# Kernel tuning notes

Measured on AMD Instinct MI355X. Metric: run time of the kernel, lower is better.

## Reference

```python
"""Hybrid decoder trunk: DEPTH layers, each = pre-RMSNorm -> three parallel causal token mixers
(stick-breaking attention, MoBA block-sparse attention, LongNet-style dilated sliding-window attention)
fed by one combined input projection, each branch projected to D_MODEL, merged with per-channel sigmoid
gates (Griffin-style), one output projection, residual; then pre-RMSNorm -> SwiGLU FFN, residual.

Inputs:  x (BATCH, SEQ, D_MODEL) float32 plus per-layer stacked parameters (leading DEPTH axis) and one
T5 relative-position bias table (N_BUCKETS, H_B + H_C) shared by all layers.
Output:  (BATCH, SEQ, D_MODEL).
"""
import math
import jax, jax.numpy as jnp
from jax import lax

D_MODEL = 2048
BATCH = 4
SEQ = 4096
DEPTH = 2

HEAD_DIM = 128
H_A = 4
H_B = 6
H_C = 6
N_HEADS = H_A + H_B + H_C
H_SOFT = H_B + H_C
MIX_WIDTH = N_HEADS * HEAD_DIM
N_BRANCH = 3
D_FF = -(-(8 * D_MODEL) // (3 * 256)) * 256
Q_BLOCK = 128
MOBA_BLOCK = 256
MOBA_TOPK = 3
MOBA_Q_CHUNK = 32
DILATIONS = ((128, 1), (512, 4), (2048, 16))
BAND_BLOCK = 128
N_BUCKETS = 32
MAX_DISTANCE = 2048
RMS_EPS = 1e-6
NEG_INF = -1e30


def rmsnorm(x, g):
    xf = x.astype(jnp.float32)
    y = xf * lax.rsqrt(jnp.mean(xf * xf, axis=-1, keepdims=True) + RMS_EPS)
    return (y * g.astype(jnp.float32)).astype(x.dtype)


def t5_bucket(dist):
    max_exact = N_BUCKETS // 2
    d = jnp.maximum(dist, 0)
    df = jnp.maximum(d, 1).astype(jnp.float32)
    large = max_exact + (jnp.log(df / max_exact) / math.log(MAX_DISTANCE / max_exact)
                         * (N_BUCKETS - max_exact)).astype(jnp.int32)
    large = jnp.minimum(large, N_BUCKETS - 1)
    return jnp.where(d < max_exact, d, large)


def stick_breaking_attention(q, k, v):
    B, H, S, hd = q.shape
    scale = hd ** -0.5
    kpos = jnp.arange(S)

    def block(i):
        t0 = i * Q_BLOCK
        qb = lax.dynamic_slice_in_dim(q, t0, Q_BLOCK, axis=2)
        z = jnp.einsum('bhqd,bhkd->bhqk', qb, k).astype(jnp.float32) * scale
        qpos = t0 + jnp.arange(Q_BLOCK)
        past = kpos[None, :] < qpos[:, None]
        log_beta = jax.nn.log_sigmoid(z)
        log_1mb = jnp.where(past, jax.nn.log_sigmoid(-z), 0.0)
        after = lax.cumsum(log_1mb, axis=3, reverse=True) - log_1mb
        w = jnp.where(past, jnp.exp(log_beta + after), 0.0)
        return jnp.einsum('bhqk,bhkd->bhqd', w.astype(v.dtype), v)

    out = lax.map(block, jnp.arange(S // Q_BLOCK))
    return jnp.moveaxis(out, 0, 2).reshape(B, H, S, hd)


def moba_attention(q, k, v, bias_table):
    B, H, S, hd = q.shape
    nb = -(-S // MOBA_BLOCK)
    s_pad = nb * MOBA_BLOCK
    pad = ((0, 0), (0, 0), (0, s_pad - S), (0, 0))
    kp, vp = jnp.pad(k, pad), jnp.pad(v, pad)
    kblk = kp.reshape(B, H, nb, MOBA_BLOCK, hd)
    vblk = vp.reshape(B, H, nb, MOBA_BLOCK, hd)
    scale = hd ** -0.5
    bias_hb = bias_table.T.astype(jnp.float32)
    n_sel = min(MOBA_TOPK, nb - 1)
    own_blk = jnp.arange(S) // MOBA_BLOCK
    if n_sel > 0:
        kmean = jnp.mean(kblk, axis=3)
        gate = jnp.einsum('bhsd,bhnd->bhsn', q, kmean).astype(jnp.float32)
        fully_past = jnp.arange(nb)[None, :] < own_blk[:, None]
        gate = jnp.where(fully_past, gate, NEG_INF)
        _, sel = lax.top_k(gate, n_sel)
        sel_ok = sel < own_blk[:, None]
    b_idx = jnp.arange(B)[:, None, None, None]
    h_idx = jnp.arange(H)[None, :, None, None]
    in_blk = jnp.arange(MOBA_BLOCK)

    def chunk(i):
        t0 = i * MOBA_Q_CHUNK
        qc = lax.dynamic_slice_in_dim(q, t0, MOBA_Q_CHUNK, axis=2)
        tq = t0 + jnp.arange(MOBA_Q_CHUNK)
        b0 = (t0 // MOBA_BLOCK) * MOBA_BLOCK
        k_own = lax.dynamic_slice_in_dim(kp, b0, MOBA_BLOCK, axis=2)
        v_own = lax.dynamic_slice_in_dim(vp, b0, MOBA_BLOCK, axis=2)
        dist = tq[:, None] - (b0 + in_blk)[None, :]
        l_own = jnp.einsum('bhqd,bhkd->bhqk', qc, k_own).astype(jnp.float32) * scale
        l_own = jnp.where(dist >= 0, l_own + bias_hb[:, t5_bucket(dist)], NEG_INF)
        if n_sel == 0:
            p = jax.nn.softmax(l_own, axis=-1).astype(v.dtype)
            return jnp.einsum('bhqk,bhkd->bhqd', p, v_own)
        sc = lax.dynamic_slice_in_dim(sel, t0, MOBA_Q_CHUNK, axis=2)
        ok = lax.dynamic_slice_in_dim(sel_ok, t0, MOBA_Q_CHUNK, axis=2)
        k_sel = kblk[b_idx, h_idx, sc]
        v_sel = vblk[b_idx, h_idx, sc]
        dist_sel = tq[:, None, None] - (sc[..., None] * MOBA_BLOCK + in_blk)
        l_sel = jnp.einsum('bhqd,bhqnkd->bhqnk', qc, k_sel).astype(jnp.float32) * scale
        l_sel = l_sel + bias_hb[h_idx[..., None], t5_bucket(dist_sel)]
        n_past = n_sel * MOBA_BLOCK
        l_sel = jnp.where(ok[..., None], l_sel, NEG_INF).reshape(B, H, MOBA_Q_CHUNK, n_past)
        p = jax.nn.softmax(jnp.concatenate([l_sel, l_own], axis=-1), axis=-1).astype(v.dtype)
        o = jnp.einsum('bhqk,bhqkd->bhqd', p[..., :n_past],
                       v_sel.reshape(B, H, MOBA_Q_CHUNK, n_past, hd))
        return o + jnp.einsum('bhqk,bhkd->bhqd', p[..., n_past:], v_own)

    out = lax.map(chunk, jnp.arange(S // MOBA_Q_CHUNK))
    return jnp.moveaxis(out, 0, 2).reshape(B, H, S, hd)


def dilated_attention(q, k, v, bias_table):
    B, H, S, hd = q.shape
    scale = hd ** -0.5
    bb = BAND_BLOCK
    qi = jnp.arange(bb)[:, None]
    kj = jnp.arange(2 * bb)[None, :]
    delta = qi + bb - kj
    outs, lses = [], []
    for window, r in DILATIONS:
        span = window // r
        L = S // r
        nb = -(-L // bb)
        Lp = nb * bb

        def to_sub(t):
            t = t.reshape(B, H, L, r, hd).swapaxes(2, 3)
            return jnp.pad(t, ((0, 0), (0, 0), (0, 0), (0, Lp - L), (0, 0)))

        def band(t):
            t = jnp.pad(to_sub(t), ((0, 0), (0, 0), (0, 0), (bb, 0), (0, 0))).reshape(B, H, r, nb + 1, bb, hd)
            return jnp.concatenate([t[:, :, :, :-1], t[:, :, :, 1:]], axis=4)

        qs = to_sub(q).reshape(B, H, r, nb, bb, hd)
        kb, vb = band(k), band(v)
        key_idx = (jnp.arange(nb)[:, None, None] - 1) * bb + kj[None]
        mask = (delta >= 0) & (delta <= span) & (key_idx >= 0)
        bias = jnp.transpose(bias_table[t5_bucket(delta * r)], (2, 0, 1)).astype(jnp.float32)
        logits = jnp.einsum('bhrnqd,bhrnkd->bhrnqk', qs, kb).astype(jnp.float32) * scale
        logits = jnp.where(mask, logits + bias[:, None, None], NEG_INF)
        m = jnp.max(logits, axis=-1, keepdims=True)
        p = jnp.exp(logits - m)
        den = jnp.sum(p, axis=-1, keepdims=True)
        o = jnp.einsum('bhrnqk,bhrnkd->bhrnqd', (p / den).astype(v.dtype), vb)
        lse = (m + jnp.log(den))[..., 0]

        def from_sub(t):
            t = t.reshape((B, H, r, Lp) + t.shape[5:])[:, :, :, :L]
            return jnp.swapaxes(t, 2, 3).reshape((B, H, S) + t.shape[4:])

        outs.append(from_sub(o))
        lses.append(from_sub(lse))
    w = jax.nn.softmax(jnp.stack(lses, axis=0), axis=0)
    return jnp.einsum('gbhs,gbhsd->bhsd', w.astype(v.dtype), jnp.stack(outs, axis=0))


def hybrid_layer(x, g_mix, w_in, q_gain, k_gain, w_branch, w_out, g_ffn, w_gu, w_down, rel_bias):
    B, S, _ = x.shape
    h = rmsnorm(x, g_mix)
    proj = h @ w_in
    qkv = proj[..., :3 * MIX_WIDTH].reshape(B, S, 3, N_HEADS, HEAD_DIM)
    qkv = jnp.transpose(qkv, (2, 0, 3, 1, 4))
    q, k, v = qkv[0], qkv[1], qkv[2]
    gates = jax.nn.sigmoid(proj[..., 3 * MIX_WIDTH:].astype(jnp.float32)).astype(x.dtype)
    gates = gates.reshape(B, S, N_BRANCH, D_MODEL)

    o_a = stick_breaking_attention(q[:, :H_A], k[:, :H_A], v[:, :H_A])
    qn = rmsnorm(q[:, H_A:], q_gain[:, None, :])
    kn = rmsnorm(k[:, H_A:], k_gain[:, None, :])
    o_b = moba_attention(qn[:, :H_B], kn[:, :H_B], v[:, H_A:H_A + H_B], rel_bias[:, :H_B])
    o_c = dilated_attention(qn[:, H_B:], kn[:, H_B:], v[:, H_A + H_B:], rel_bias[:, H_B:])

    def flat(o):
        return jnp.transpose(o, (0, 2, 1, 3)).reshape(B, S, -1)

    ea, eb = H_A * HEAD_DIM, (H_A + H_B) * HEAD_DIM
    merged = (gates[:, :, 0] * (flat(o_a) @ w_branch[:ea])
              + gates[:, :, 1] * (flat(o_b) @ w_branch[ea:eb])
              + gates[:, :, 2] * (flat(o_c) @ w_branch[eb:]))
    x = x + merged @ w_out

    h2 = rmsnorm(x, g_ffn)
    gu = h2 @ w_gu
    x = x + (jax.nn.silu(gu[..., :D_FF]) * gu[..., D_FF:]) @ w_down
    return x


def setup_inputs(seed: int = 0) -> dict:
    key = jax.random.key(seed)
    ks = jax.random.split(key, 11)

    def nrm(k, shape, s):
        return jax.random.normal(k, shape, jnp.float32) * s

    return {
        'x': nrm(ks[0], (BATCH, SEQ, D_MODEL), 1.0),
        'g_mix': 1.0 + nrm(ks[1], (DEPTH, D_MODEL), 0.02),
        'w_in': nrm(ks[2], (DEPTH, D_MODEL, 3 * MIX_WIDTH + N_BRANCH * D_MODEL), D_MODEL ** -0.5),
        'q_gain': 1.0 + nrm(ks[3], (DEPTH, H_SOFT, HEAD_DIM), 0.02),
        'k_gain': 1.0 + nrm(ks[4], (DEPTH, H_SOFT, HEAD_DIM), 0.02),
        'w_branch': nrm(ks[5], (DEPTH, MIX_WIDTH, D_MODEL), (MIX_WIDTH / N_BRANCH) ** -0.5),
        'w_out': nrm(ks[6], (DEPTH, D_MODEL, D_MODEL), D_MODEL ** -0.5),
        'g_ffn': 1.0 + nrm(ks[7], (DEPTH, D_MODEL), 0.02),
        'w_gu': nrm(ks[8], (DEPTH, D_MODEL, 2 * D_FF), D_MODEL ** -0.5),
        'w_down': nrm(ks[9], (DEPTH, D_FF, D_MODEL), D_FF ** -0.5),
        'rel_bias': nrm(ks[10], (N_BUCKETS, H_SOFT), 0.5),
    }


def reference(x, g_mix, w_in, q_gain, k_gain, w_branch, w_out, g_ffn, w_gu, w_down, rel_bias):
    for l in range(DEPTH):
        x = hybrid_layer(x, g_mix[l], w_in[l], q_gain[l], k_gain[l], w_branch[l], w_out[l],
                         g_ffn[l], w_gu[l], w_down[l], rel_bias)
    return x
```

## Files before the change

### kernel.hip

```cpp
#include <hip/hip_runtime.h>
#include <hip/hip_cooperative_groups.h>
#include <cstdio>
#include <cstdint>
namespace cg = cooperative_groups;

#ifndef MK_DUP_PRO
#define MK_DUP_PRO 1
#define MK_DUP_BIG 1
#define MK_DUP_BR 1
#define MK_DUP_ATT 1
#define MK_DUP_SYNC 1
#endif
#ifndef MK_PH_END
#define MK_PH_END 15
#endif
#ifndef MK_COOP
#define MK_COOP 1
#endif

namespace pg8 {
#define PG8_LAS __attribute__((address_space(3)))
typedef unsigned short bf16_t;
typedef short bf16x8 __attribute__((ext_vector_type(8)));
typedef float f32x4 __attribute__((ext_vector_type(4)));
typedef unsigned u32x4 __attribute__((ext_vector_type(4)));
typedef unsigned u32x2 __attribute__((ext_vector_type(2)));
constexpr int BM = 256, BK = 64, HALF = 128, HTB = HALF * BK * 2, STAGE_BYTES = 8 * HTB, NXCD = 8, WGM = 8;

__host__ __device__ __forceinline__ int lds_byte(int r, int c) { const int st = (r >> 4) * 2 + (c >> 5), rr = r & 15, cc = c & 31, ob = rr * 64 + cc * 2; return st * 1024 + (ob ^ (((ob >> 9) & 1) << 5)); }
__host__ __device__ __forceinline__ void stage_rc(int b, int& R, int& C) { const int st = b / 1024, sb = b % 1024, swz = sb ^ (((sb >> 9) & 1) << 5); R = (st >> 1) * 16 + swz / 64; C = (st & 1) * 32 + (swz % 64) / 2; }
__host__ __device__ __forceinline__ int perm32(int rho) { const int n = rho >> 4, i = rho & 15; return 8 * (i >> 2) + 4 * n + (i & 3); }

struct Unit { int pm, pn; };
struct Gemm { const bf16_t* A; const bf16_t* Bt; int lda, ldb, M, N, K; };

struct StaticOrder {
    int nM, nN, nwg, G, c;
    __host__ __device__ void init(int M, int N, int G_, int c_) { nM = M / BM; nN = N / BM; nwg = nM * nN; G = G_; c = c_; }
    __host__ __device__ bool next(int i, Unit& u) const {
        const int L = i * G + c; if (L >= nwg) return false;
        int wgid = L; { const int q = nwg / NXCD, r = nwg % NXCD, xcd = wgid % NXCD, off = wgid / NXCD; wgid = (xcd < r ? xcd * (q + 1) : r * (q + 1) + (xcd - r) * q) + off; }
        const int nig = WGM * nN, gid = wgid / nig, fm = gid * WGM, gsz = (nM - fm) < WGM ? (nM - fm) : WGM;
        u.pm = fm + ((wgid % nig) % gsz); u.pn = (wgid % nig) / gsz; return true;
    }
};

typedef float f32x2c_t __attribute__((ext_vector_type(2))); typedef __bf16 bf16x2c_t __attribute__((ext_vector_type(2)));
__device__ __forceinline__ unsigned cvt_pk_bf16(float lo, float hi) { f32x2c_t v = {lo, hi}; bf16x2c_t b = __builtin_convertvector(v, bf16x2c_t); return __builtin_bit_cast(unsigned, b); }
__device__ __forceinline__ float bf_lo(unsigned w) { return __uint_as_float(w << 16); }
__device__ __forceinline__ float bf_hi(unsigned w) { return __uint_as_float(w & 0xffff0000u); }
__device__ __forceinline__ float sigmoidf_(float v) { return __builtin_amdgcn_rcpf(1.0f + __builtin_amdgcn_exp2f(v * -1.4426950408889634f)); }


struct EpiIn {
    static constexpr bool PERM = true;
    bf16_t* qkv; bf16_t* gates; const float* ss;
    __device__ __forceinline__ void operator()(const f32x4 (&acc)[2][2][4][2], const Unit& u, int wr, int wc, int fr, int fq) const {
        const int row0 = u.pm * BM + wr * 64 + fr; const bool isg = u.pn >= 24;
        bf16_t* base = isg ? gates : qkv; const int col0 = (isg ? u.pn - 24 : u.pn) * BM + wc * 32 + 8 * fq;
        float ssv[2][4];
#pragma unroll
        for (int ai = 0; ai < 2; ++ai)
#pragma unroll
            for (int m = 0; m < 4; ++m) ssv[ai][m] = ss[row0 + ai * HALF + m * 16];
#pragma unroll
        for (int ai = 0; ai < 2; ++ai)
#pragma unroll
            for (int m = 0; m < 4; ++m) { const int row = row0 + ai * HALF + m * 16; const float rs = rsqrtf(ssv[ai][m] * (1.0f / 2048.0f) + 1e-6f);
                bf16_t* rowp = base + (size_t)row * 6144 + col0;
#pragma unroll
                for (int bj = 0; bj < 2; ++bj) { f32x4 v0 = acc[ai][bj][m][0] * rs, v1 = acc[ai][bj][m][1] * rs;
                    if (isg) { v0 = (f32x4){sigmoidf_(v0[0]), sigmoidf_(v0[1]), sigmoidf_(v0[2]), sigmoidf_(v0[3])}; v1 = (f32x4){sigmoidf_(v1[0]), sigmoidf_(v1[1]), sigmoidf_(v1[2]), sigmoidf_(v1[3])}; }
                    u32x4 w; w.x = cvt_pk_bf16(v0[0], v0[1]); w.y = cvt_pk_bf16(v0[2], v0[3]); w.z = cvt_pk_bf16(v1[0], v1[1]); w.w = cvt_pk_bf16(v1[2], v1[3]);
                    *(u32x4*)(rowp + bj * HALF) = w; } }
    }
};
struct EpiGU {
    static constexpr bool PERM = true;
    bf16_t* act; const float* ss;
    __device__ __forceinline__ void operator()(const f32x4 (&acc)[2][2][4][2], const Unit& u, int wr, int wc, int fr, int fq) const {
        const int row0 = u.pm * BM + wr * 64 + fr; const int col0 = u.pn * HALF + wc * 32 + 8 * fq;
        float ssv[2][4];
#pragma unroll
        for (int ai = 0; ai < 2; ++ai)
#pragma unroll
            for (int m = 0; m < 4; ++m) ssv[ai][m] = ss[row0 + ai * HALF + m * 16];
#pragma unroll
        for (int ai = 0; ai < 2; ++ai)
#pragma unroll
            for (int m = 0; m < 4; ++m) { const int row = row0 + ai * HALF + m * 16; const float rs = rsqrtf(ssv[ai][m] * (1.0f / 2048.0f) + 1e-6f);
                float r[8];
#pragma unroll
                for (int n = 0; n < 2; ++n)
#pragma unroll
                    for (int e = 0; e < 4; ++e) { const float g = acc[ai][0][m][n][e] * rs, up = acc[ai][1][m][n][e] * rs; r[n * 4 + e] = g * sigmoidf_(g) * up; }
                u32x4 w; w.x = cvt_pk_bf16(r[0], r[1]); w.y = cvt_pk_bf16(r[2], r[3]); w.z = cvt_pk_bf16(r[4], r[5]); w.w = cvt_pk_bf16(r[6], r[7]);
                *(u32x4*)(act + (size_t)row * 5632 + col0) = w; }
    }
};
struct EpiBranch {
    static constexpr bool PERM = true;
    bf16_t* merged; const bf16_t* gates; int gcol; int first;
    __device__ __forceinline__ void operator()(const f32x4 (&acc)[2][2][4][2], const Unit& u, int wr, int wc, int fr, int fq) const {
        const int row0 = u.pm * BM + wr * 64 + fr; const int col0 = u.pn * BM + wc * 32 + 8 * fq;
#pragma unroll
        for (int aq = 0; aq < 4; ++aq) { const int ai = aq >> 1, m0 = 2 * (aq & 1);
            u32x4 gw[2][2], pw[2][2];
#pragma unroll
            for (int mm = 0; mm < 2; ++mm)
#pragma unroll
                for (int bj = 0; bj < 2; ++bj) { const int row = row0 + ai * HALF + (m0 + mm) * 16, col = col0 + bj * HALF;
                    gw[mm][bj] = *(const u32x4*)(gates + (size_t)row * 6144 + gcol + col);
                    pw[mm][bj] = first ? (u32x4){0u, 0u, 0u, 0u} : *(const u32x4*)(merged + (size_t)row * 6144 + col); }
#pragma unroll
            for (int mm = 0; mm < 2; ++mm)
#pragma unroll
                for (int bj = 0; bj < 2; ++bj) { const int m = m0 + mm; const int row = row0 + ai * HALF + m * 16, col = col0 + bj * HALF;
                    const u32x4 g_ = gw[mm][bj], p_ = pw[mm][bj]; float r[8];
                    r[0] = bf_lo(g_.x) * acc[ai][bj][m][0][0] + bf_lo(p_.x); r[1] = bf_hi(g_.x) * acc[ai][bj][m][0][1] + bf_hi(p_.x);
                    r[2] = bf_lo(g_.y) * acc[ai][bj][m][0][2] + bf_lo(p_.y); r[3] = bf_hi(g_.y) * acc[ai][bj][m][0][3] + bf_hi(p_.y);
                    r[4] = bf_lo(g_.z) * acc[ai][bj][m][1][0] + bf_lo(p_.z); r[5] = bf_hi(g_.z) * acc[ai][bj][m][1][1] + bf_hi(p_.z);
                    r[6] = bf_lo(g_.w) * acc[ai][bj][m][1][2] + bf_lo(p_.w); r[7] = bf_hi(g_.w) * acc[ai][bj][m][1][3] + bf_hi(p_.w);
                    u32x4 w; w.x = cvt_pk_bf16(r[0], r[1]); w.y = cvt_pk_bf16(r[2], r[3]); w.z = cvt_pk_bf16(r[4], r[5]); w.w = cvt_pk_bf16(r[6], r[7]);
                    *(u32x4*)(merged + (size_t)row * 6144 + col) = w; }
            asm volatile("" ::: "memory");
        }
    }
};
struct EpiResid {
    static constexpr bool PERM = true;
    const float* base; float* out; bf16_t* xb; float* ss;
    __device__ __forceinline__ void operator()(const f32x4 (&acc)[2][2][4][2], const Unit& u, int wr, int wc, int fr, int fq) const {
        const int row0 = u.pm * BM + wr * 64 + fr; const int col0 = u.pn * BM + wc * 32 + 8 * fq;
#pragma unroll
        for (int aq = 0; aq < 4; ++aq) { const int ai = aq >> 1, m0 = 2 * (aq & 1);
            f32x4 bv[2][2][2];
#pragma unroll
            for (int mm = 0; mm < 2; ++mm)
#pragma unroll
                for (int bj = 0; bj < 2; ++bj) { const size_t off = (size_t)(row0 + ai * HALF + (m0 + mm) * 16) * 2048 + col0 + bj * HALF;
                    bv[mm][bj][0] = *(const f32x4*)(base + off); bv[mm][bj][1] = *(const f32x4*)(base + off + 4); }
#pragma unroll
            for (int mm = 0; mm < 2; ++mm) { const int m = m0 + mm; const int row = row0 + ai * HALF + m * 16; float sq = 0.f;
#pragma unroll
                for (int bj = 0; bj < 2; ++bj) { const size_t off = (size_t)row * 2048 + col0 + bj * HALF;
                    const f32x4 o0 = bv[mm][bj][0] + acc[ai][bj][m][0], o1 = bv[mm][bj][1] + acc[ai][bj][m][1];
                    *(f32x4*)(out + off) = o0; *(f32x4*)(out + off + 4) = o1;
                    sq += (o0[0] * o0[0] + o0[1] * o0[1]) + (o0[2] * o0[2] + o0[3] * o0[3]) + (o1[0] * o1[0] + o1[1] * o1[1]) + (o1[2] * o1[2] + o1[3] * o1[3]);
                    if (xb) { u32x4 w; w.x = cvt_pk_bf16(o0[0], o0[1]); w.y = cvt_pk_bf16(o0[2], o0[3]); w.z = cvt_pk_bf16(o1[0], o1[1]); w.w = cvt_pk_bf16(o1[2], o1[3]); *(u32x4*)(xb + off) = w; } }
                if (ss) { sq += __shfl_xor(sq, 16); sq += __shfl_xor(sq, 32); if (fq == 0) atomicAdd(ss + row, sq); } }
            asm volatile("" ::: "memory");
        }
    }
};

template <class Epi, class Sched>
__device__ __forceinline__ void gemm_phase(PG8_LAS unsigned char* lds, const Gemm g, const Sched& S, const Epi& E, const int tid) {
// ... 20 lines not shown
#define PG8_WAIT_L(n) asm volatile("s_waitcnt lgkmcnt(" #n ")" ::: "memory")
#define PG8_BAR __builtin_amdgcn_s_barrier()
#define PG8_SCHED __builtin_amdgcn_sched_barrier(0)
    Unit cur, nxt; int ui = 0;
    if (!S.next(0, cur)) return;
    f32x4 acc[2][2][4][2];
#pragma unroll
    for (int a = 0; a < 2; ++a)
#pragma unroll
        for (int b = 0; b < 2; ++b)
#pragma unroll
            for (int m = 0; m < 4; ++m)
#pragma unroll
                for (int n = 0; n < 2; ++n) acc[a][b][m][n] = (f32x4){0.f, 0.f, 0.f, 0.f};
    bf16x8 At[4][2], B0[2][2], B1[2][2];
    const char* cA = (const char*)g.A + (size_t)cur.pm * tstepA; const char* cB = (const char*)g.Bt + (size_t)cur.pn * tstepB;
    PG8_STAGE(PG8_SB(0, 0), cB, voffB); PG8_STAGE(PG8_SB(0, 1), cB + hstepB, voffB); PG8_STAGE(PG8_SA(0, 0), cA, voffA); PG8_STAGE(PG8_SA(0, 1), cA + hstepA, voffA);
    if (wr == 1) PG8_BAR;
    PG8_WAIT_V(2); PG8_BAR;
    PG8_STAGE(PG8_SB(1, 0), cB + kstep, voffB); PG8_STAGE(PG8_SA(1, 0), cA + kstep, voffA); PG8_STAGE(PG8_SB(1, 1), cB + hstepB + kstep, voffB);
    PG8_WAIT_V(6); PG8_BAR;
    for (;;) {
        const bool has_next = S.next(ui + 1, nxt);
        const char* nA = has_next ? (const char*)g.A + (size_t)nxt.pm * tstepA : cA; const char* nB = has_next ? (const char*)g.Bt + (size_t)nxt.pn * tstepB : cB;
        for (int t = 0; t < nt; t += 2) {
            const bool last = (t == nt - 2);
            const char* a1 = cA + (size_t)(t + 1) * kstep;
            const char* a2 = last ? nA : cA + (size_t)(t + 2) * kstep; const char* b2 = last ? nB : cB + (size_t)(t + 2) * kstep;
            const char* a3 = a2 + kstep; const char* b3 = b2 + kstep;
            PG8_LDB(B0, 0, 0); PG8_LDB(B1, 0, 1); PG8_SCHED; PG8_LDA(At, 0, 0); PG8_STAGE(PG8_SA(1, 1), a1 + hstepA, voffA);
            PG8_WAIT_V(8); PG8_WAIT_L(0); PG8_BAR; PG8_MMA(0, 0, At, B0); PG8_MMA(0, 1, At, B1); PG8_BAR; PG8_SCHED;
            PG8_LDA(At, 0, 1); PG8_STAGE(PG8_SB(0, 0), b2, voffB); PG8_STAGE(PG8_SB(0, 1), b2 + hstepB, voffB); PG8_STAGE(PG8_SA(0, 0), a2, voffA);
            PG8_WAIT_V(8); PG8_WAIT_L(0); PG8_BAR; PG8_MMA(1, 0, At, B0); PG8_MMA(1, 1, At, B1); PG8_BAR; PG8_SCHED;
            PG8_LDB(B0, 1, 0); PG8_LDB(B1, 1, 1); PG8_SCHED; PG8_LDA(At, 1, 0); PG8_STAGE(PG8_SA(0, 1), a2 + hstepA, voffA);
            PG8_WAIT_V(8); PG8_WAIT_L(0); PG8_BAR; PG8_MMA(0, 0, At, B0); PG8_MMA(0, 1, At, B1); PG8_BAR; PG8_SCHED;
            PG8_LDA(At, 1, 1); PG8_STAGE(PG8_SB(1, 0), b3, voffB); PG8_STAGE(PG8_SB(1, 1), b3 + hstepB, voffB); PG8_STAGE(PG8_SA(1, 0), a3, voffA);
            PG8_WAIT_V(8); PG8_WAIT_L(0); PG8_BAR; PG8_MMA(1, 0, At, B0); PG8_MMA(1, 1, At, B1); PG8_BAR; PG8_SCHED;
        }
        if (wr == 0) PG8_BAR;
        E(acc, cur, wr, wc, fr, fq);
        if (!has_next) break;
#pragma unroll
        for (int a = 0; a < 2; ++a)
#pragma unroll
            for (int b = 0; b < 2; ++b)
#pragma unroll
                for (int m = 0; m < 4; ++m)
#pragma unroll
                    for (int n = 0; n < 2; ++n) acc[a][b][m][n] = (f32x4){0.f, 0.f, 0.f, 0.f};
        cur = nxt; cA = nA; cB = nB; ++ui;
        if (wr == 1) PG8_BAR;
    }
    PG8_WAIT_V(0);
    PG8_BAR;
#undef PG8_SA
#undef PG8_SB
#undef PG8_STAGE
#undef PG8_LDA
#undef PG8_LDB
#undef PG8_MMA
#undef PG8_WAIT_V
#undef PG8_WAIT_L
#undef PG8_BAR
#undef PG8_SCHED
}
}

#define GAS __attribute__((address_space(1)))
#define LAS __attribute__((address_space(3)))
typedef unsigned short bf16_t;
typedef short bf16x8 __attribute__((ext_vector_type(8)));
typedef short s16x4 __attribute__((ext_vector_type(4)));
typedef float f32x4 __attribute__((ext_vector_type(4)));
typedef float f32x16 __attribute__((ext_vector_type(16)));
typedef unsigned u32x4 __attribute__((ext_vector_type(4)));
typedef unsigned u32x2 __attribute__((ext_vector_type(2)));

constexpr int DM = 2048, BATCH = 4, SEQ = 4096, M = BATCH * SEQ, DFF = 5632, NIN = 12288, NGU = 11264, QKVP = 6144;
constexpr int NWAVES = 8, NTHR = 512;
constexpr size_t MiB = 1u << 20;
constexpr size_t WS_CTR = 0, WS_SS = 64 * 1024, WS_LUT = 512 * 1024, WS_KM = 1 * MiB;
constexpr size_t WS_WIN = 4 * MiB, WS_WBR = 100 * MiB, WS_WOUT = 116 * MiB, WS_WGU = 132 * MiB, WS_WDN = 220 * MiB;
constexpr size_t WS_XB = 264 * MiB, WS_QKV = 328 * MiB, WS_GATES = 520 * MiB, WS_END = 712 * MiB;
constexpr int LDS_BYTES = 132096;
constexpr int ATT_V_OFF = 0, ATT_LUT_OFF = 65536, ATT_KM_OFF = 81920, MISC_OFF = 131072;

struct Args {
    const float* x; const float* g_mix; const float* w_in; const float* q_gain; const float* k_gain; const float* w_branch; const float* w_out;
    const float* g_ffn; const float* w_gu; const float* w_down; const float* rel_bias;
    float* out; unsigned char* ws; int ph_lo, ph_hi;
};

__device__ __forceinline__ unsigned f2bf(float f) { unsigned u = __builtin_bit_cast(unsigned, f); return (u + 0x7fffu + ((u >> 16) & 1u)) >> 16; }
__device__ __forceinline__ unsigned pk2(float lo, float hi) { return pg8::cvt_pk_bf16(lo, hi); }
__device__ __forceinline__ float wave_sum(float v) {
#pragma unroll
    for (int o = 1; o < 64; o <<= 1) v += __shfl_xor(v, o);
    return v;
}

template <bool GU>
__device__ __forceinline__ void transpose_item(const float* W, const float* gk, int K, int N, bf16_t* WT, LAS float* scr, int item, int lane) {
    const int nblk = N / 32, kb = item / nblk, nb = item % nblk, k0 = 64 * kb, n0 = 32 * nb;
    float v[32];
#pragma unroll
    for (int i = 0; i < 32; ++i) v[i] = W[(size_t)(k0 + 2 * i + (lane >> 5)) * N + n0 + (lane & 31)];
#pragma unroll
    for (int i = 0; i < 32; ++i) { const int kk = 2 * i + (lane >> 5); if (gk) v[i] *= gk[k0 + kk]; scr[kk * 33 + (lane & 31)] = v[i]; }
    asm volatile("s_waitcnt lgkmcnt(0)" ::: "memory");
    const int c = lane & 7;
#pragma unroll
    for (int j = 0; j < 4; ++j) { const int n = (lane >> 3) + 8 * j; const LAS float* s = scr + (8 * c) * 33 + n;
        u32x4 o; o.x = pk2(s[0 * 33], s[1 * 33]); o.y = pk2(s[2 * 33], s[3 * 33]); o.z = pk2(s[4 * 33], s[5 * 33]); o.w = pk2(s[6 * 33], s[7 * 33]);
        int col = n0 + n, drow;
        if (GU) { const int half = col >= DFF ? 1 : 0, jj = col - half * DFF; drow = 256 * (jj >> 7) + 128 * half + (jj & 127); } else drow = col;
        *(u32x4*)(WT + (size_t)drow * K + k0 + 8 * c) = o; }
    asm volatile("s_waitcnt lgkmcnt(0)" ::: "memory");
}

__device__ __forceinline__ void phase_prologue(const Args& a, LAS unsigned char* lds, int tid, int lane, int wave) {
    unsigned char* ws = a.ws;
    LAS float* scr = (LAS float*)(lds + wave * 16384);
    int NGW = gridDim.x * NWAVES; asm volatile("" : "+s"(NGW));
    const int gw = blockIdx.x * NWAVES + wave;
    constexpr int I_IN = (DM / 64) * (NIN / 32), I_BR = (DM / 64) * (DM / 32), I_OUT = I_BR, I_GU = (DM / 64) * (NGU / 32), I_DN = (DFF / 64) * (DM / 32);
    constexpr int I_LAYER = I_IN + I_BR + I_OUT + I_GU + I_DN;
    for (int it = gw; it < 2 * I_LAYER; it += NGW) {
        const int l = it / I_LAYER; int r = it % I_LAYER;
        if (r < I_IN) { transpose_item<false>(a.w_in + (size_t)l * DM * NIN, a.g_mix + l * DM, DM, NIN, (bf16_t*)(ws + WS_WIN) + (size_t)l * NIN * DM, scr, r, lane); continue; } r -= I_IN;
        if (r < I_BR) { transpose_item<false>(a.w_branch + (size_t)l * DM * DM, nullptr, DM, DM, (bf16_t*)(ws + WS_WBR) + (size_t)l * DM * DM, scr, r, lane); continue; } r -= I_BR;
        if (r < I_OUT) { transpose_item<false>(a.w_out + (size_t)l * DM * DM, nullptr, DM, DM, (bf16_t*)(ws + WS_WOUT) + (size_t)l * DM * DM, scr, r, lane); continue; } r -= I_OUT;
        if (r < I_GU) { transpose_item<true>(a.w_gu + (size_t)l * DM * NGU, a.g_ffn + l * DM, DM, NGU, (bf16_t*)(ws + WS_WGU) + (size_t)l * NGU * DM, scr, r, lane); continue; } r -= I_GU;
        transpose_item<false>(a.w_down + (size_t)l * DFF * DM, nullptr, DFF, DM, (bf16_t*)(ws + WS_WDN) + (size_t)l * DM * DFF, scr, r, lane);
    }
    float* ss = (float*)(ws + WS_SS);
    for (int m = gw; m < M; m += NGW) {
        const f32x4* xr = (const f32x4*)(a.x + (size_t)m * DM) + lane; u32x2* o8 = (u32x2*)((bf16_t*)(ws + WS_XB) + (size_t)m * DM) + lane;
        float s = 0.f;
#pragma unroll
        for (int j = 0; j < 8; ++j) { const f32x4 v = xr[64 * j]; s += (v.x * v.x + v.y * v.y) + (v.z * v.z + v.w * v.w); u32x2 w; w.x = pk2(v.x, v.y); w.y = pk2(v.z, v.w); o8[64 * j] = w; }
        s = wave_sum(s);
        if (lane == 0) ss[m] = s;
    }
    int NGT = gridDim.x * NTHR; asm volatile("" : "+s"(NGT));
    const int gt = blockIdx.x * NTHR + tid;
    for (int i = gt; i < 3 * M; i += NGT) ss[M + i] = 0.f;
    if (gt < 1024) ((unsigned*)(ws + WS_CTR))[gt] = 0u;
    float* lut = (float*)(ws + WS_LUT);
    for (int i = gt; i < 12 * 4096; i += NGT) { const int hs = i >> 12, d = i & 4095; int bucket;
        if (d < 16) bucket = d; else { const float df = (float)d; int large = 16 + (int)(logf(df / 16.0f) / 4.852030263919617f * 16.0f); bucket = large < 31 ? large : 31; }
        lut[i] = a.rel_bias[bucket * 12 + hs] * 1.4426950408889634f; }
}

__device__ __forceinline__ void phase_qknorm(const Args& a, int l, LAS unsigned char* lds, int tid, int lane, int wave) {
    bf16_t* qkv = (bf16_t*)(a.ws + WS_QKV); float* kmean = (float*)(a.ws + WS_KM);
    LAS float* red = (LAS float*)lds;
    for (int it = blockIdx.x; it < 1536; it += gridDim.x) {
        const int kind = it / 768, rem = it % 768, b = rem / 192, hs = (rem % 192) / 16, blk = rem % 16;
        const float* gain = (kind ? a.k_gain : a.q_gain) + (size_t)l * 12 * 128 + hs * 128 + (lane & 15) * 8;
        float gn[8];
#pragma unroll
        for (int e = 0; e < 8; ++e) gn[e] = gain[e];
        bf16_t* base = qkv + (size_t)(b * SEQ + blk * 256 + wave * 32) * QKVP + kind * 2048 + (4 + hs) * 128 + (lane & 15) * 8;
        float ks[8];
#pragma unroll
        for (int e = 0; e < 8; ++e) ks[e] = 0.f;
        u32x4 wv[8];
// ... 287 lines not shown
    store_o(o, 1.0f / l, Ob + (size_t)(b * SEQ + t) * OP + hg * 128, lane);
}

__device__ __forceinline__ void unit_sb(const Args& a, bf16_t* Ob, int OP, int b, int ha, int qb, LAS unsigned char* lds, int tid, int lane, int wave) {
    asm volatile("" : "+v"(lane));
    const bf16_t* qkv = (const bf16_t*)(a.ws + WS_QKV);
    LAS unsigned char* vl = lds + ATT_V_OFF + wave * 8192;
    const int h = lane >> 5, t0 = qb * 256, tw = t0 + 32 * wave, t = tw + (lane & 31);
    const bf16_t* Kb = qkv + (size_t)b * SEQ * QKVP + 2048 + ha * 128; const bf16_t* Vb = Kb + 2048;
    bf16x8 qf[8]; load_q(qf, qkv + (size_t)(b * SEQ + t) * QKVP + ha * 128, lane);
    f32x16 o[4];
#pragma unroll
    for (int c = 0; c < 4; ++c) o[c] = (f32x16){0.f, 0.f, 0.f, 0.f, 0.f, 0.f, 0.f, 0.f, 0.f, 0.f, 0.f, 0.f, 0.f, 0.f, 0.f, 0.f};
    float R = 0.f;
    for (int kt = tw >> 5; kt >= 0; --kt) {
        f32x16 sacc;
        { bf16x8 kc[8]; load_k(kc, Kb, 32 * kt, 1, lane); sacc = qk(kc, qf); }
        { u32x4 vr[8]; load_v(vr, Vb, 32 * kt, 1, lane); stage_v(vl, vr, lane); }
        const int dbase = t - 32 * kt;
        float lb[16], g[4], gp[4];
#pragma unroll
        for (int i = 0; i < 4; ++i) { g[i] = 0.f;
#pragma unroll
            for (int j = 0; j < 4; ++j) { const int r = 4 * i + j; const int kap = 8 * i + 4 * h + j; const bool past = kap < dbase;
                const float z = sacc[r] * SCALE; const float sp = __logf(1.0f + __expf(-fabsf(z)));
                lb[r] = fminf(z, 0.f) - sp; g[i] += past ? (lb[r] - z) : 0.f; }
            gp[i] = __shfl_xor(g[i], 32); }
        float sg[4]; sg[3] = 0.f; sg[2] = g[3] + gp[3]; sg[1] = sg[2] + g[2] + gp[2]; sg[0] = sg[1] + g[1] + gp[1];
        const float tot = sg[0] + g[0] + gp[0];
#pragma unroll
        for (int i = 0; i < 4; ++i) { const float basei = sg[i] + R + (h == 0 ? gp[i] : 0.f);
            float suf = 0.f;
#pragma unroll
            for (int j = 3; j >= 0; --j) { const int r = 4 * i + j; const int kap = 8 * i + 4 * h + j; const bool past = kap < dbase;
                const float l1 = past ? (lb[r] - sacc[r] * SCALE) : 0.f;
                lb[r] = past ? __expf(lb[r] + suf + basei) : 0.f; suf += l1; } }
        R += tot;
        bf16x8 P0, P1; pack_p(lb, P0, P1);
        pv(o, vl, P0, P1, lane);
        if (__all(R < -110.0f)) break;
    }
    store_o(o, 1.0f, Ob + (size_t)(b * SEQ + t) * OP + ha * 128, lane);
}

__device__ __forceinline__ void phase_attention(const Args& a, int l, int rep, LAS unsigned char* lds, int tid, int lane, int wave) {
    unsigned* ctr0 = (unsigned*)(a.ws + WS_CTR) + (l + 2 * rep) * 64;
    bf16_t* Ob = l == 0 ? (bf16_t*)a.out : (bf16_t*)(a.ws + WS_QKV); const int OP = l == 0 ? DM : QKVP;
    volatile LAS unsigned* misc = (volatile LAS unsigned*)(lds + MISC_OFF);
    int xq = (int)((unsigned)__builtin_amdgcn_s_getreg((3 << 11) | 20) & 7u), left = 8;
    for (;;) {
        __syncthreads();
        if (tid == 0) misc[0] = atomicAdd(ctr0 + xq * 8, 1u);
        __syncthreads();
        const int j = (int)misc[0];
        if (j >= 128) { if (--left == 0) break; xq = (xq + 1) & 7; continue; }
        if (j < 48) { const int qb = 15 - j / 3, bh = 3 * xq + j % 3; unit_moba(a, l, Ob, OP, bh / 6, bh % 6, qb, lds, tid, lane, wave); }
        else if (j < 96) { const int jj = j - 48, qb = jj % 16, bh = 3 * xq + jj / 16; unit_dilated(a, l, Ob, OP, bh / 6, bh % 6, qb, lds, tid, lane, wave); }
        else { const int jj = j - 96, qb = 15 - jj / 2, bh = 2 * xq + jj % 2; unit_sb(a, Ob, OP, bh / 4, bh % 4, qb, lds, tid, lane, wave); }
    }
}
}

__device__ __forceinline__ void grid_barrier(unsigned* bar, unsigned k) {
    asm volatile("s_waitcnt vmcnt(0) lgkmcnt(0)" ::: "memory");
    __syncthreads();
    if (threadIdx.x == 0) {
        const unsigned G = gridDim.x, g = blockIdx.x & 7u, nloc = (G - g + 7u) >> 3, ngrp = G < 8u ? G : 8u;
        __builtin_amdgcn_fence(__ATOMIC_RELEASE, "agent");
        asm volatile("s_waitcnt vmcnt(0)" ::: "memory");
        const unsigned old = __hip_atomic_fetch_add(bar + 64 * g, 1u, __ATOMIC_RELAXED, __HIP_MEMORY_SCOPE_AGENT);
        if (old + 1u == nloc * k) __hip_atomic_fetch_add(bar + 512, 1u, __ATOMIC_RELAXED, __HIP_MEMORY_SCOPE_AGENT);
        unsigned spins = 0;
        while (__hip_atomic_load(bar + 512, __ATOMIC_RELAXED, __HIP_MEMORY_SCOPE_AGENT) < ngrp * k) { __builtin_amdgcn_s_sleep(2); if (++spins > (1u << 24)) break; }
        __builtin_amdgcn_fence(__ATOMIC_ACQUIRE, "agent");
        asm volatile("s_waitcnt vmcnt(0)" ::: "memory");
    }
    __syncthreads();
}

__global__ void __launch_bounds__(NTHR, 2) hybrid_fwd(Args a_) {
    __shared__ __attribute__((aligned(16))) unsigned char lds_raw[LDS_BYTES];
    LAS unsigned char* lds = (LAS unsigned char*)lds_raw;
    const int ph_lo = a_.ph_lo, ph_hi = a_.ph_hi;
    for (int ph = ph_lo; ph < ph_hi; ++ph) {
        {
        constexpr int rep = 0;
        int tid = threadIdx.x; asm volatile("" : "+v"(tid));
        const int lane = tid & 63, wave = __builtin_amdgcn_readfirstlane(tid >> 6);
        const __attribute__((address_space(4))) Args* ap = (const __attribute__((address_space(4))) Args*)__builtin_amdgcn_kernarg_segment_ptr(); asm volatile("" : "+s"(ap));
        Args a; a.x = ap->x; a.g_mix = ap->g_mix; a.w_in = ap->w_in; a.q_gain = ap->q_gain; a.k_gain = ap->k_gain; a.w_branch = ap->w_branch; a.w_out = ap->w_out;
        a.g_ffn = ap->g_ffn; a.w_gu = ap->w_gu; a.w_down = ap->w_down; a.rel_bias = ap->rel_bias; a.out = ap->out; a.ws = ap->ws; a.ph_lo = 0; a.ph_hi = 0;
        unsigned char* ws = a.ws;
        const int G = gridDim.x, cidx = blockIdx.x;
        float* ss = (float*)(ws + WS_SS);
        bf16_t* xb = (bf16_t*)(ws + WS_XB); bf16_t* qkv = (bf16_t*)(ws + WS_QKV); bf16_t* gates = (bf16_t*)(ws + WS_GATES);
        bf16_t* ob = qkv; bf16_t* merged = qkv + 2048; bf16_t* act = qkv;
        if (ph == 0) phase_prologue(a, lds, tid, lane, wave);
        else {
            const int l = (ph - 1) / 7, k = (ph - 1) % 7;
            if (k == 0) {
                pg8::Gemm g{xb, (const bf16_t*)(ws + WS_WIN) + (size_t)l * NIN * DM, DM, DM, M, NIN, DM}; pg8::StaticOrder S; S.init(M, NIN, G, cidx);
                pg8::EpiIn E{qkv, gates, ss + (size_t)(2 * l) * M};
                pg8::gemm_phase<pg8::EpiIn, pg8::StaticOrder>(lds, g, S, E, tid);
            } else if (k == 1) phase_qknorm(a, l, lds, tid, lane, wave);
            else if (k == 2) att::phase_attention(a, l, rep, lds, tid, lane, wave);
            else if (k == 3) {
                const bf16_t* wbt = (const bf16_t*)(ws + WS_WBR) + (size_t)l * DM * DM;
                for (int br = 0; br < 3; ++br) {
                    const int k0 = br == 0 ? 0 : (br == 1 ? 512 : 1280), kl = br == 0 ? 512 : 768;
                    pg8::Gemm g{(l == 0 ? (const bf16_t*)a.out : ob) + k0, wbt + k0, l == 0 ? DM : QKVP, DM, M, DM, kl}; pg8::StaticOrder S; S.init(M, DM, G, cidx);
                    pg8::EpiBranch E{merged, gates, br * 2048, br == 0 ? 1 : 0};
                    pg8::gemm_phase<pg8::EpiBranch, pg8::StaticOrder>(lds, g, S, E, tid);
                }
            } else if (k == 4 || k == 6) {
                const bool dn = (k == 6);
                pg8::Gemm g{dn ? act : merged, dn ? (const bf16_t*)(ws + WS_WDN) + (size_t)l * DM * DFF : (const bf16_t*)(ws + WS_WOUT) + (size_t)l * DM * DM,
                            dn ? DFF : QKVP, dn ? DFF : DM, M, DM, dn ? DFF : DM};
                pg8::StaticOrder S; S.init(M, DM, G, cidx);
                const float* base = (l == 0 && !dn) ? a.x : a.out;
                const bool lastp = dn && (l == 1);
                pg8::EpiResid E{base, a.out, lastp ? nullptr : xb, lastp ? nullptr : ss + (size_t)(2 * l + (dn ? 2 : 1)) * M};
                pg8::gemm_phase<pg8::EpiResid, pg8::StaticOrder>(lds, g, S, E, tid);
            } else {
                pg8::Gemm g{xb, (const bf16_t*)(ws + WS_WGU) + (size_t)l * NGU * DM, DM, DM, M, NGU, DM}; pg8::StaticOrder S; S.init(M, NGU, G, cidx);
                pg8::EpiGU E{act, ss + (size_t)(2 * l + 1) * M};
                pg8::gemm_phase<pg8::EpiGU, pg8::StaticOrder>(lds, g, S, E, tid);
            }
        }
        }
        if (ph + 1 < ph_hi) {
            if (ph == ph_lo) cg::this_grid().sync();
            else grid_barrier((unsigned*)(a_.ws + WS_CTR) + 256, (unsigned)(ph - ph_lo));
        }
    }
}

__global__ void fill_const(float* o, int n, float v) { for (int i = blockIdx.x * blockDim.x + threadIdx.x; i < n; i += gridDim.x * blockDim.x) o[i] = v; }
extern "C" void kernel_launch(void* const* d_in, const int* in_sizes, int n_in, void* d_out, int out_size, void* d_ws, size_t ws_size, hipStream_t stream) {
    static int grid = 0;
    if (grid == 0) {
        if (n_in != 11 || in_sizes[0] != M * DM || out_size != M * DM || ws_size < WS_END) { fprintf(stderr, "kernel_launch: unexpected shapes / workspace (n_in %d, ws %zu); nothing launched\n", n_in, ws_size); grid = -1; return; }
        int dev = 0, cus = 0, per_cu = 0;
        if (hipGetDevice(&dev) != hipSuccess || hipDeviceGetAttribute(&cus, hipDeviceAttributeMultiprocessorCount, dev) != hipSuccess || cus < 1) cus = 256;
        if (hipOccupancyMaxActiveBlocksPerMultiprocessor(&per_cu, hybrid_fwd, NTHR, 0) != hipSuccess || per_cu < 1) per_cu = 1;
        (void)hipGetLastError();
        grid = cus * per_cu;
    }
    if (grid < 0) return;
    Args a{};
    a.x = (const float*)d_in[0]; a.g_mix = (const float*)d_in[1]; a.w_in = (const float*)d_in[2]; a.q_gain = (const float*)d_in[3]; a.k_gain = (const float*)d_in[4];
    a.w_branch = (const float*)d_in[5]; a.w_out = (const float*)d_in[6]; a.g_ffn = (const float*)d_in[7]; a.w_gu = (const float*)d_in[8]; a.w_down = (const float*)d_in[9];
    a.rel_bias = (const float*)d_in[10]; a.out = (float*)d_out; a.ws = (unsigned char*)d_ws;
#if MK_COOP
    a.ph_lo = 0; a.ph_hi = MK_PH_END;
    void* args[] = {&a};
    hipError_t e = hipLaunchCooperativeKernel((void*)hybrid_fwd, dim3(grid), dim3(NTHR), args, 0, stream);
    if (e != hipSuccess) fprintf(stderr, "kernel_launch: cooperative launch failed: %s (grid %d)\n", hipGetErrorString(e), grid);
#else
    for (int ph = 0; ph < MK_PH_END; ++ph) { a.ph_lo = ph; a.ph_hi = ph + 1; hipLaunchKernelGGL(hybrid_fwd, dim3(grid), dim3(NTHR), 0, stream, a); }
#endif
}
```

Baseline: 5.190 ms.

## Fuse per-head QK RMSNorm and key block means into input projection epilogue

```diff
diff --git a/kernel.hip b/kernel.hip
--- a/kernel.hip
+++ b/kernel.hip
@@ -54,25 +54,76 @@
 
 struct EpiIn {
     static constexpr bool PERM = true;
-    bf16_t* qkv; bf16_t* gates; const float* ss;
+    bf16_t* qkv; bf16_t* gates; const float* ss; const float* qg; const float* kg; float* kmean; PG8_LAS unsigned char* xl;
     __device__ __forceinline__ void operator()(const f32x4 (&acc)[2][2][4][2], const Unit& u, int wr, int wc, int fr, int fq) const {
         const int row0 = u.pm * BM + wr * 64 + fr; const bool isg = u.pn >= 24;
         bf16_t* base = isg ? gates : qkv; const int col0 = (isg ? u.pn - 24 : u.pn) * BM + wc * 32 + 8 * fq;
-        float ssv[2][4];
+        float rsv[2][4];
 #pragma unroll
         for (int ai = 0; ai < 2; ++ai)
 #pragma unroll
-            for (int m = 0; m < 4; ++m) ssv[ai][m] = ss[row0 + ai * HALF + m * 16];
+            for (int m = 0; m < 4; ++m) rsv[ai][m] = ss[row0 + ai * HALF + m * 16];
 #pragma unroll
         for (int ai = 0; ai < 2; ++ai)
 #pragma unroll
-            for (int m = 0; m < 4; ++m) { const int row = row0 + ai * HALF + m * 16; const float rs = rsqrtf(ssv[ai][m] * (1.0f / 2048.0f) + 1e-6f);
-                bf16_t* rowp = base + (size_t)row * 6144 + col0;
-#pragma unroll
-                for (int bj = 0; bj < 2; ++bj) { f32x4 v0 = acc[ai][bj][m][0] * rs, v1 = acc[ai][bj][m][1] * rs;
-                    if (isg) { v0 = (f32x4){sigmoidf_(v0[0]), sigmoidf_(v0[1]), sigmoidf_(v0[2]), sigmoidf_(v0[3])}; v1 = (f32x4){sigmoidf_(v1[0]), sigmoidf_(v1[1]), sigmoidf_(v1[2]), sigmoidf_(v1[3])}; }
-                    u32x4 w; w.x = cvt_pk_bf16(v0[0], v0[1]); w.y = cvt_pk_bf16(v0[2], v0[3]); w.z = cvt_pk_bf16(v1[0], v1[1]); w.w = cvt_pk_bf16(v1[2], v1[3]);
+            for (int m = 0; m < 4; ++m) rsv[ai][m] = rsqrtf(rsv[ai][m] * (1.0f / 2048.0f) + 1e-6f);
+        const int sec = u.pn >> 3, hp = u.pn & 7; const bool soft = (u.pn < 16) && (hp >= 2);
+        if (!soft) {
+#pragma unroll
+            for (int ai = 0; ai < 2; ++ai)
+#pragma unroll
+                for (int m = 0; m < 4; ++m) { const int row = row0 + ai * HALF + m * 16; const float rs = rsv[ai][m];
+                    bf16_t* rowp = base + (size_t)row * 6144 + col0;
+#pragma unroll
+                    for (int bj = 0; bj < 2; ++bj) { f32x4 v0 = acc[ai][bj][m][0] * rs, v1 = acc[ai][bj][m][1] * rs;
+                        if (isg) { v0 = (f32x4){sigmoidf_(v0[0]), sigmoidf_(v0[1]), sigmoidf_(v0[2]), sigmoidf_(v0[3])}; v1 = (f32x4){sigmoidf_(v1[0]), sigmoidf_(v1[1]), sigmoidf_(v1[2]), sigmoidf_(v1[3])}; }
+                        u32x4 w; w.x = cvt_pk_bf16(v0[0], v0[1]); w.y = cvt_pk_bf16(v0[2], v0[3]); w.z = cvt_pk_bf16(v1[0], v1[1]); w.w = cvt_pk_bf16(v1[2], v1[3]);
+                        *(u32x4*)(rowp + bj * HALF) = w; } }
+            return;
+        }
+        PG8_LAS float* part = (PG8_LAS float*)xl; PG8_LAS float* colsum = (PG8_LAS float*)(xl + 8192);
+#pragma unroll
+        for (int ai = 0; ai < 2; ++ai)
+#pragma unroll
+            for (int m = 0; m < 4; ++m)
+#pragma unroll
+                for (int bj = 0; bj < 2; ++bj) { const f32x4 a0 = acc[ai][bj][m][0] * rsv[ai][m], a1 = acc[ai][bj][m][1] * rsv[ai][m];
+                    float s = (a0[0] * a0[0] + a0[1] * a0[1]) + (a0[2] * a0[2] + a0[3] * a0[3]) + (a1[0] * a1[0] + a1[1] * a1[1]) + (a1[2] * a1[2] + a1[3] * a1[3]);
+                    s += __shfl_xor(s, 16); s += __shfl_xor(s, 32);
+                    if (fq == 0) part[((ai * HALF + wr * 64 + m * 16 + fr) * 2 + bj) * 4 + wc] = s; }
+        asm volatile("s_waitcnt lgkmcnt(0)" ::: "memory"); __builtin_amdgcn_s_barrier(); asm volatile("" ::: "memory");
+        const bool km = (sec == 1) && (hp <= 4);
+        const float* gbase = (sec ? kg : qg) + (2 * hp - 4) * 128 + wc * 32 + 8 * fq;
+        float gn[2][8], cs[2][8];
+#pragma unroll
+        for (int bj = 0; bj < 2; ++bj)
+#pragma unroll
+            for (int e = 0; e < 8; ++e) { gn[bj][e] = gbase[bj * 128 + e]; cs[bj][e] = 0.f; }
+#pragma unroll
+        for (int ai = 0; ai < 2; ++ai)
+#pragma unroll
+            for (int m = 0; m < 4; ++m) { const int rl = ai * HALF + wr * 64 + m * 16 + fr; bf16_t* rowp = base + (size_t)(u.pm * BM + rl) * 6144 + col0;
+#pragma unroll
+                for (int bj = 0; bj < 2; ++bj) { const f32x4 p = *(const PG8_LAS f32x4*)(part + (rl * 2 + bj) * 4);
+                    const float sc = rsv[ai][m] * rsqrtf(((p[0] + p[1]) + (p[2] + p[3])) * (1.0f / 128.0f) + 1e-6f);
+                    float r[8];
+#pragma unroll
+                    for (int e = 0; e < 4; ++e) { r[e] = acc[ai][bj][m][0][e] * sc * gn[bj][e]; r[4 + e] = acc[ai][bj][m][1][e] * sc * gn[bj][4 + e]; }
+#pragma unroll
+                    for (int e = 0; e < 8; ++e) cs[bj][e] += r[e];
+                    u32x4 w; w.x = cvt_pk_bf16(r[0], r[1]); w.y = cvt_pk_bf16(r[2], r[3]); w.z = cvt_pk_bf16(r[4], r[5]); w.w = cvt_pk_bf16(r[6], r[7]);
                     *(u32x4*)(rowp + bj * HALF) = w; } }
+        if (km) {
+#pragma unroll
+            for (int bj = 0; bj < 2; ++bj)
+#pragma unroll
+                for (int e = 0; e < 8; ++e) { float c = cs[bj][e]; c += __shfl_xor(c, 1); c += __shfl_xor(c, 2); c += __shfl_xor(c, 4); c += __shfl_xor(c, 8);
+                    if (fr == 0) colsum[wr * 256 + bj * 128 + wc * 32 + 8 * fq + e] = c; }
+            asm volatile("s_waitcnt lgkmcnt(0)" ::: "memory"); __builtin_amdgcn_s_barrier(); asm volatile("" ::: "memory");
+            if (wr == 0) { const int c = wc * 64 + fq * 16 + fr;
+                const int hs = 2 * hp - 4 + (c >> 7);
+                kmean[((size_t)((u.pm >> 4) * 6 + hs) * 16 + (u.pm & 15)) * 128 + (c & 127)] = (colsum[c] + colsum[256 + c]) * (1.0f / 256.0f); }
+        }
     }
 };
 struct EpiGU {
@@ -259,7 +310,7 @@
 constexpr size_t WS_CTR = 0, WS_SS = 64 * 1024, WS_LUT = 512 * 1024, WS_KM = 1 * MiB;
 constexpr size_t WS_WIN = 4 * MiB, WS_WBR = 100 * MiB, WS_WOUT = 116 * MiB, WS_WGU = 132 * MiB, WS_WDN = 220 * MiB;
 constexpr size_t WS_XB = 264 * MiB, WS_QKV = 328 * MiB, WS_GATES = 520 * MiB, WS_END = 712 * MiB;
-constexpr int LDS_BYTES = 132096;
+constexpr int LDS_BYTES = 142336;
 constexpr int ATT_V_OFF = 0, ATT_LUT_OFF = 65536, ATT_KM_OFF = 81920, MISC_OFF = 131072;
 
 struct Args {
@@ -713,6 +764,7 @@
     __shared__ __attribute__((aligned(16))) unsigned char lds_raw[LDS_BYTES];
     LAS unsigned char* lds = (LAS unsigned char*)lds_raw;
     const int ph_lo = a_.ph_lo, ph_hi = a_.ph_hi;
+    int n_grid = 0;
     for (int ph = ph_lo; ph < ph_hi; ++ph) {
         {
         constexpr int rep = 0;
@@ -731,9 +783,9 @@
             const int l = (ph - 1) / 7, k = (ph - 1) % 7;
             if (k == 0) {
                 pg8::Gemm g{xb, (const bf16_t*)(ws + WS_WIN) + (size_t)l * NIN * DM, DM, DM, M, NIN, DM}; pg8::StaticOrder S; S.init(M, NIN, G, cidx);
-                pg8::EpiIn E{qkv, gates, ss + (size_t)(2 * l) * M};
+                pg8::EpiIn E{qkv, gates, ss + (size_t)(2 * l) * M, a.q_gain + (size_t)l * 12 * 128, a.k_gain + (size_t)l * 12 * 128, (float*)(ws + WS_KM), lds + 132096};
                 pg8::gemm_phase<pg8::EpiIn, pg8::StaticOrder>(lds, g, S, E, tid);
-            } else if (k == 1) phase_qknorm(a, l, lds, tid, lane, wave);
+            } else if (k == 1) {   }
             else if (k == 2) att::phase_attention(a, l, rep, lds, tid, lane, wave);
             else if (k == 3) {
                 const bf16_t* wbt = (const bf16_t*)(ws + WS_WBR) + (size_t)l * DM * DM;
@@ -761,7 +813,7 @@
         }
         if (ph + 1 < ph_hi) {
             if (ph == ph_lo) cg::this_grid().sync();
-            else grid_barrier((unsigned*)(a_.ws + WS_CTR) + 256, (unsigned)(ph - ph_lo));
+            else if ((ph - 1) % 7 != 0) { ++n_grid; grid_barrier((unsigned*)(a_.ws + WS_CTR) + 256, (unsigned)n_grid); }
         }
     }
 }
```

New measurement: 5.068 ms. -2.3%, faster.
